# Optimization experiments

Measured on AMD Instinct MI355X. Metric: run time of the kernel, lower is better.

## Reference

```python
import math
import jax, jax.numpy as jnp
from jax import lax

D_MODEL = 1024
BATCH = 8
SEQ = 2048
DEPTH = 4
DEC_BATCH = 128
DEC_SEQ = 8
PAST_LEN = 8192

N_MIXERS = 3
N_ATTN_LAYERS = (DEPTH + 2) // 3
N_SSM_LAYERS = (DEPTH + 1) // 3
N_POOL_LAYERS = DEPTH // 3

HEAD_DIM = 64
N_HEADS = D_MODEL // HEAD_DIM
N_KV_HEADS = 4
GQA_GROUP = N_HEADS // N_KV_HEADS
WINDOW = 128
BLOCK_Q = 128
Q_DIM = N_HEADS * HEAD_DIM
KV_DIM = N_KV_HEADS * HEAD_DIM
QKV_DIM = Q_DIM + 2 * KV_DIM
REL_BUCKETS = 32
REL_MAX_DIST = 128

D_INNER = 2 * D_MODEL
SSM_HEAD_DIM = 64
SSM_HEADS = D_INNER // SSM_HEAD_DIM
SSM_GROUPS = 4
SSM_HEADS_PER_GROUP = SSM_HEADS // SSM_GROUPS
D_STATE = 128
CONV_WIDTH = 4
CONV_DIM = D_INNER + 2 * SSM_GROUPS * D_STATE
SSM_IN_DIM = D_INNER + CONV_DIM + SSM_HEADS
SSD_CHUNK = 128
RMS_EPS = 1e-5

POOL_WINDOWS = (2, 4, 8, 16)
POOL_GROUPS = len(POOL_WINDOWS)
POOL_GROUP_DIM = D_MODEL // POOL_GROUPS
POOL_STATE_LEN = max(POOL_WINDOWS) - 1

D_FF = -(-8 * D_MODEL // (3 * 256)) * 256

DEEPNORM_ALPHA = (2 * DEPTH) ** 0.25
DEEPNORM_BETA = (8 * DEPTH) ** -0.25
LN_EPS = 1e-5


def _layer_norm(x, g, b):
    xf = x.astype(jnp.float32)
    mu = xf.mean(-1, keepdims=True)
    var = jnp.square(xf - mu).mean(-1, keepdims=True)
    return (xf - mu) * lax.rsqrt(var + LN_EPS) * g + b


def _swiglu(x, wg, wu, wd):
    return (jax.nn.silu(x @ wg) * (x @ wu)) @ wd


def _t5_bucket(dist):
    n = jnp.maximum(dist, 0)
    max_exact = REL_BUCKETS // 2
    nf = jnp.maximum(n, 1).astype(jnp.float32)
    large = max_exact + (jnp.log(nf / max_exact) / math.log(REL_MAX_DIST / max_exact)
                         * (REL_BUCKETS - max_exact)).astype(jnp.int32)
    large = jnp.minimum(large, REL_BUCKETS - 1)
    return jnp.where(n < max_exact, n, large)


def _qkv(x, w_qkv, b_qkv):
    h = x @ w_qkv + b_qkv
    lead = x.shape[:-1]
    q = h[..., :Q_DIM].reshape(*lead, N_KV_HEADS, GQA_GROUP, HEAD_DIM)
    k = h[..., Q_DIM:Q_DIM + KV_DIM].reshape(*lead, N_KV_HEADS, HEAD_DIM)
    v = h[..., Q_DIM + KV_DIM:].reshape(*lead, N_KV_HEADS, HEAD_DIM)
    return q, k, v


def _sink_attention(q, k, v, dist, valid, rel_bias, sinks):
    s = jnp.einsum('...qkgd,...skd->...kgqs', q, k).astype(jnp.float32) * (HEAD_DIM ** -0.5)
    bias = rel_bias.astype(jnp.float32)[_t5_bucket(dist)]
    bias = jnp.moveaxis(bias, -1, 0).reshape(N_KV_HEADS, GQA_GROUP, *dist.shape)
    s = jnp.where(valid, s + bias, -jnp.inf)
    sink = sinks.astype(jnp.float32).reshape(N_KV_HEADS, GQA_GROUP, 1, 1)
    m = jnp.maximum(s.max(-1, keepdims=True), sink)
    p = jnp.exp(s - m)
    w = p / (p.sum(-1, keepdims=True) + jnp.exp(sink - m))
    return jnp.einsum('...kgqs,...skd->...qkgd', w, v.astype(jnp.float32))


def _swa_prompt(x, w_qkv, b_qkv, w_o, b_o, sinks, rel_bias):
    b, l, _ = x.shape
    nb = l // BLOCK_Q
    q, k, v = _qkv(x, w_qkv, b_qkv)
    qb = q.reshape(b, nb, BLOCK_Q, N_KV_HEADS, GQA_GROUP, HEAD_DIM)

    def band(t):
        tb = t.reshape(b, nb, BLOCK_Q, N_KV_HEADS, HEAD_DIM)
        prev = jnp.concatenate([jnp.zeros_like(tb[:, :1]), tb[:, :-1]], axis=1)
        return jnp.concatenate([prev, tb], axis=2)

    qi = jnp.arange(BLOCK_Q, dtype=jnp.int32)
    si = jnp.arange(2 * BLOCK_Q, dtype=jnp.int32)
    dist = qi[:, None] + BLOCK_Q - si[None, :]
    kpos = jnp.arange(nb, dtype=jnp.int32)[:, None] * BLOCK_Q + si[None, :] - BLOCK_Q
    valid = (dist >= 0) & (dist < WINDOW) & (kpos[:, None, :] >= 0)
    o = _sink_attention(qb, band(k), band(v), dist, valid[:, None, None], rel_bias, sinks)
    y = o.reshape(b, l, Q_DIM) @ w_o + b_o
    return y, k[:, -WINDOW:], v[:, -WINDOW:]


def _swa_sample(x, k_buf, v_buf, start, w_qkv, b_qkv, w_o, b_o, sinks, rel_bias):
    b, l, _ = x.shape
    q, k, v = _qkv(x, w_qkv, b_qkv)
    k_all = jnp.concatenate([k_buf.astype(k.dtype), k], axis=1)
    v_all = jnp.concatenate([v_buf.astype(v.dtype), v], axis=1)
    qpos = start + jnp.arange(l, dtype=jnp.int32)
    kpos = start - WINDOW + jnp.arange(WINDOW + l, dtype=jnp.int32)
    dist = qpos[:, None] - kpos[None, :]
    valid = (dist >= 0) & (dist < WINDOW)
    o = _sink_attention(q, k_all, v_all, dist, valid, rel_bias, sinks)
    y = o.reshape(b, l, Q_DIM) @ w_o + b_o
    return y, k_all[:, -WINDOW:], v_all[:, -WINDOW:]


def _ssd_scan(x, dt, a, bm, cm, h0, chunk):
    b, l = x.shape[:2]
    nc = l // chunk

    def to_chunks(t):
        return jnp.moveaxis(t.astype(jnp.float32).reshape(b, nc, chunk, *t.shape[2:]), 1, 0)

    causal = jnp.tril(jnp.ones((chunk, chunk), dtype=bool))[None, :, :, None, None]

    def step(h, inp):
        xc, dtc, bc, cc = inp
        acum = jnp.cumsum(dtc * a, axis=1)
        seg = acum[:, :, None] - acum[:, None, :]
        lmat = jnp.exp(jnp.where(causal, seg, -jnp.inf))
        cb = jnp.einsum('btgn,bsgn->btsg', cc, bc)
        w = cb[..., None] * lmat * dtc[:, None]
        y = jnp.einsum('btsgr,bsgrp->btgrp', w, xc)
        y = y + jnp.einsum('btgn,bgrpn->btgrp', cc, h) * jnp.exp(acum)[..., None]
        decay = jnp.exp(acum[:, -1:] - acum) * dtc
        h = h * jnp.exp(acum[:, -1])[..., None, None] + jnp.einsum('bsgn,bsgrp->bgrpn', bc, decay[..., None] * xc)
        return h, y

    h, ys = lax.scan(step, h0, (to_chunks(x), to_chunks(dt), to_chunks(bm), to_chunks(cm)))
    return jnp.moveaxis(ys, 0, 1).reshape(x.shape), h


def _mamba2(x, conv_state, ssm_state, w_in, conv_w, conv_b, dt_bias, a_log, d_skip, norm_w, w_out):
    b, l, _ = x.shape
    zxbcdt = x @ w_in
    z = zxbcdt[..., :D_INNER]
    xbc = zxbcdt[..., D_INNER:D_INNER + CONV_DIM]
    dt = zxbcdt[..., D_INNER + CONV_DIM:]
    xpad = jnp.concatenate([conv_state.astype(xbc.dtype), xbc], axis=1)
    conv = conv_b + sum(xpad[:, j:j + l] * conv_w[j] for j in range(CONV_WIDTH))
    xbc = jax.nn.silu(conv)
    gbn = SSM_GROUPS * D_STATE
    xs = xbc[..., :D_INNER].reshape(b, l, SSM_GROUPS, SSM_HEADS_PER_GROUP, SSM_HEAD_DIM)
    bm = xbc[..., D_INNER:D_INNER + gbn].reshape(b, l, SSM_GROUPS, D_STATE)
    cm = xbc[..., D_INNER + gbn:].reshape(b, l, SSM_GROUPS, D_STATE)
    dt = jax.nn.softplus(dt.astype(jnp.float32) + dt_bias).reshape(b, l, SSM_GROUPS, SSM_HEADS_PER_GROUP)
    a = -jnp.exp(a_log.astype(jnp.float32)).reshape(SSM_GROUPS, SSM_HEADS_PER_GROUP)
    h0 = ssm_state.astype(jnp.float32).reshape(b, SSM_GROUPS, SSM_HEADS_PER_GROUP, SSM_HEAD_DIM, D_STATE)
    y, h = _ssd_scan(xs, dt, a, bm, cm, h0, min(SSD_CHUNK, l))
    y = y + d_skip.reshape(SSM_GROUPS, SSM_HEADS_PER_GROUP, 1) * xs
    y = y.reshape(b, l, D_INNER) * jax.nn.silu(z.astype(jnp.float32))
    yg = y.reshape(b, l, SSM_GROUPS, D_INNER // SSM_GROUPS)
    yg = yg * lax.rsqrt(jnp.mean(yg * yg, -1, keepdims=True) + RMS_EPS)
    y = yg.reshape(b, l, D_INNER) * norm_w
    new_h = h.reshape(b, SSM_HEADS, SSM_HEAD_DIM, D_STATE)
    return y @ w_out, xpad[:, -(CONV_WIDTH - 1):], new_h


def _pool_mixer(x, prefix, start, pool_w, pool_scale):
    b, l, _ = x.shape
    xf = x.astype(jnp.float32)
    xp = jnp.concatenate([prefix.astype(jnp.float32), xf], axis=1)
    cs = jnp.concatenate([jnp.zeros((b, 1, D_MODEL), jnp.float32), jnp.cumsum(xp, axis=1)], axis=1)
    hi = cs[:, POOL_STATE_LEN + 1:]
    pos = start + jnp.arange(l, dtype=jnp.int32)
    outs = []
    for g, w in enumerate(POOL_WINDOWS):
        sl = slice(g * POOL_GROUP_DIM, (g + 1) * POOL_GROUP_DIM)
        lo = cs[:, POOL_STATE_LEN + 1 - w:POOL_STATE_LEN + 1 - w + l, sl]
        cnt = jnp.minimum(pos + 1, w).astype(jnp.float32)[None, :, None]
        diff = (hi[..., sl] - lo) / cnt - xf[..., sl]
        outs.append(diff @ pool_w[g])
    y = jnp.concatenate(outs, axis=-1) * pool_scale
    return y, xp[:, -POOL_STATE_LEN:]


def setup_inputs(seed: int = 0) -> dict:
    key = jax.random.key(seed)
    ks = iter(jax.random.split(key, 32))

    def nrm(shape, scale):
        return jax.random.normal(next(ks), shape, jnp.float32) * scale

    def unif(shape, lo, hi):
        return jax.random.uniform(next(ks), shape, jnp.float32, lo, hi)

    beta = DEEPNORM_BETA
    x_prompt = nrm((BATCH, SEQ, D_MODEL), 1.0)
    x_sample = nrm((DEC_BATCH, DEC_SEQ, D_MODEL), 1.0)
    cache_k = nrm((N_ATTN_LAYERS, DEC_BATCH, WINDOW, N_KV_HEADS, HEAD_DIM), 1.0)
    cache_v = nrm((N_ATTN_LAYERS, DEC_BATCH, WINDOW, N_KV_HEADS, HEAD_DIM), beta)
    state_conv = nrm((N_SSM_LAYERS, DEC_BATCH, CONV_WIDTH - 1, CONV_DIM), 1.0)
    state_ssm = nrm((N_SSM_LAYERS, DEC_BATCH, SSM_HEADS, SSM_HEAD_DIM, D_STATE), 0.1)
    state_pool = nrm((N_POOL_LAYERS, DEC_BATCH, POOL_STATE_LEN, D_MODEL), 1.0)
    rel_bias = nrm((REL_BUCKETS, N_HEADS), 0.5)
    w_qk = nrm((N_ATTN_LAYERS, D_MODEL, Q_DIM + KV_DIM), D_MODEL ** -0.5)
    w_v = nrm((N_ATTN_LAYERS, D_MODEL, KV_DIM), D_MODEL ** -0.5 * beta)
    attn_w_qkv = jnp.concatenate([w_qk, w_v], axis=-1)
# ... rest of the reference not shown
```

## Files before the change

### kernel.hip

```cpp
#include <hip/hip_runtime.h>
#include <cstdio>
#include <cstdint>

#define LAS __attribute__((address_space(3)))
#define GAS __attribute__((address_space(1)))
typedef unsigned short bf16_t;
typedef short bf16x8 __attribute__((ext_vector_type(8)));
typedef float f32x4 __attribute__((ext_vector_type(4)));
typedef float f32x2 __attribute__((ext_vector_type(2)));
typedef unsigned u32x4 __attribute__((ext_vector_type(4)));
typedef unsigned u32x2 __attribute__((ext_vector_type(2)));

constexpr int D = 1024;
constexpr int PB = 8, PL = 2048, MP = PB * PL;
constexpr int SB = 128, SL = 8, MS = SB * SL;
constexpr int M = MP + MS;
constexpr int NKV = 4, HD = 64, NHQ = 16, WIN = 128;
constexpr int QKV_N = 1536, KCOL = 1024, VCOL = 1280;
constexpr int FF = 2816, GU_N = 2 * FF;
constexpr int DI = 2048, CONV_D = 3072, SSM_IN = 5152, SSM_INP = 5376, SH = 32, SP = 64, SN = 128;
constexpr int XBC_COL = 2048, DT_COL = 5120;
constexpr int DEPTH = 4;
constexpr float LN_EPS = 1e-5f, RMS_EPS = 1e-5f;
constexpr float ALPHA = 1.6817928305074290f;
// ... 425 lines not shown
        }
#pragma unroll
    for (int rg = 0; rg < 4; ++rg) {
        u32x2 w0, w1;
        w0.x = pk2(o0[4 * rg] * inv, o0[4 * rg + 1] * inv); w0.y = pk2(o0[4 * rg + 2] * inv, o0[4 * rg + 3] * inv);
        w1.x = pk2(o1[4 * rg] * inv, o1[4 * rg + 1] * inv); w1.y = pk2(o1[4 * rg + 2] * inv, o1[4 * rg + 3] * inv);
        *(u32x2*)(orow + 8 * rg + 4 * h) = w0; *(u32x2*)(orow + 32 + 8 * rg + 4 * h) = w1;
    }
}

__device__ __forceinline__ void phase_attn(const bf16_t* QKV, bf16_t* O, const float* ck, const float* cv, const float* rel_bias, const float* sinks,
                                           float* kS, float* vS, LAS unsigned char* lds, int tid, int wave, int lane) {
    LAS float* tbl = (LAS float*)(lds + AT_TBL);
    LAS bf16_t* Ks = (LAS bf16_t*)(lds + AT_K);
    LAS bf16_t* Vts = (LAS bf16_t*)(lds + AT_V);
    for (int i = tid; i < 16 * 192; i += NTHREADS) { const int hd = i / 192, dist = (i - hd * 192) - 31; tbl[i] = (dist >= 0 && dist < WIN) ? rel_bias[t5_bucket(dist) * NHQ + hd] : -INFINITY; }
    const int l31 = lane & 31, h = lane >> 5;
    for (int u = blockIdx.x; u < 1024; u += gridDim.x) {
        __syncthreads();
        if (u < 512) {
            const int kv = u & 3, qb = (u >> 2) & 15, b = u >> 6;
            const int prow0 = b * PL + qb * 128 - 128;
#pragma unroll
            for (int i = 0; i < 4; ++i) { const int pi = tid + NTHREADS * i, r = pi >> 3, c = pi & 7;
                u32x4 v = {0u, 0u, 0u, 0u};
                if (qb > 0 || r >= 128) v = *(const u32x4*)(QKV + (size_t)(prow0 + r) * QKV_N + KCOL + kv * HD + c * 8);
                *(LAS u32x4*)(Ks + r * AT_KSTR + c * 8) = v; }
#pragma unroll
            for (int i = 0; i < 2; ++i) { const int task = tid + NTHREADS * i, kp = task >> 3, dc = task & 7;
                u32x4 v0 = {0u, 0u, 0u, 0u}, v1 = v0;
                if (qb > 0 || kp >= 64) { const bf16_t* vp = QKV + (size_t)(prow0 + 2 * kp) * QKV_N + VCOL + kv * HD + dc * 8; v0 = *(const u32x4*)vp; v1 = *(const u32x4*)(vp + QKV_N); }
                LAS unsigned* d = (LAS unsigned*)(Vts + (dc * 8) * AT_VSTR + 2 * kp);
                d[0 * (AT_VSTR / 2)] = (v0.x & 0xffffu) | (v1.x << 16); d[1 * (AT_VSTR / 2)] = (v0.x >> 16) | (v1.x & 0xffff0000u);
                d[2 * (AT_VSTR / 2)] = (v0.y & 0xffffu) | (v1.y << 16); d[3 * (AT_VSTR / 2)] = (v0.y >> 16) | (v1.y & 0xffff0000u);
                d[4 * (AT_VSTR / 2)] = (v0.z & 0xffffu) | (v1.z << 16); d[5 * (AT_VSTR / 2)] = (v0.z >> 16) | (v1.z & 0xffff0000u);
                d[6 * (AT_VSTR / 2)] = (v0.w & 0xffffu) | (v1.w << 16); d[7 * (AT_VSTR / 2)] = (v0.w >> 16) | (v1.w & 0xffff0000u); }
            __syncthreads();
            const int g = wave >> 1, qh = wave & 1, head = kv * 4 + g;
            const float sink = sinks[head];
#pragma unroll 1
            for (int sbk = 0; sbk < 2; ++sbk) {
                const int q0 = qh * 64 + sbk * 32;
                const size_t row = (size_t)b * PL + qb * 128 + q0 + l31;
                bf16x8 qf[4];
#pragma unroll
                for (int ds = 0; ds < 4; ++ds) qf[ds] = *(const bf16x8*)(QKV + row * QKV_N + head * HD + 16 * ds + 8 * h);
                attn_sub(Ks, Vts, tbl + head * 192, qf, q0, q0 + l31 + 128, qb == 0 ? 128 : 0, sink, O + row * D + head * HD, lane);
            }
        } else {
            const int us = u - 512, kv = us & 3, b = us >> 2;
            for (int pi = tid; pi < 160 * 8; pi += NTHREADS) { const int r = pi >> 3, c = pi & 7;
                u32x4 kw = {0u, 0u, 0u, 0u}, v0 = kw;
                if (r < WIN) { const size_t src = ((size_t)(b * WIN + r) * NKV + kv) * HD + c * 8;
                    const f32x4 a = *(const f32x4*)(ck + src), a2 = *(const f32x4*)(ck + src + 4), e = *(const f32x4*)(cv + src), e2 = *(const f32x4*)(cv + src + 4);
                    kw.x = pk2(a[0], a[1]); kw.y = pk2(a[2], a[3]); kw.z = pk2(a2[0], a2[1]); kw.w = pk2(a2[2], a2[3]);
                    v0.x = pk2(e[0], e[1]); v0.y = pk2(e[2], e[3]); v0.z = pk2(e2[0], e2[1]); v0.w = pk2(e2[2], e2[3]);
                    if (r >= SL) { const size_t dst = ((size_t)(b * WIN + r - SL) * NKV + kv) * HD + c * 8;
                        *(f32x4*)(kS + dst) = a; *(f32x4*)(kS + dst + 4) = a2; *(f32x4*)(vS + dst) = e; *(f32x4*)(vS + dst + 4) = e2; }
                } else if (r < WIN + SL) { const bf16_t* p = QKV + (size_t)(MP + b * SL + (r - WIN)) * QKV_N + kv * HD + c * 8; kw = *(const u32x4*)(p + KCOL); v0 = *(const u32x4*)(p + VCOL); }
                *(LAS u32x4*)(Ks + r * AT_KSTR + c * 8) = kw;
                LAS bf16_t* d = Vts + (c * 8) * AT_VSTR + r;
                d[0 * AT_VSTR] = (bf16_t)(v0.x & 0xffffu); d[1 * AT_VSTR] = (bf16_t)(v0.x >> 16); d[2 * AT_VSTR] = (bf16_t)(v0.y & 0xffffu); d[3 * AT_VSTR] = (bf16_t)(v0.y >> 16);
                d[4 * AT_VSTR] = (bf16_t)(v0.z & 0xffffu); d[5 * AT_VSTR] = (bf16_t)(v0.z >> 16); d[6 * AT_VSTR] = (bf16_t)(v0.w & 0xffffu); d[7 * AT_VSTR] = (bf16_t)(v0.w >> 16); }
            __syncthreads();
            if (wave == 0) {
                const int g = l31 >> 3, si = l31 & 7, head = kv * 4 + g;
                const size_t row = (size_t)MP + b * SL + si;
                bf16x8 qf[4];
#pragma unroll
                for (int ds = 0; ds < 4; ++ds) qf[ds] = *(const bf16x8*)(QKV + row * QKV_N + head * HD + 16 * ds + 8 * h);
                attn_sub(Ks, Vts, tbl + head * 192, qf, 0, 128 + si, 0, sinks[head], O + row * D + head * HD, lane);
            }
        }
    }
}

constexpr int SS_PT = 136;
constexpr int SS_BRM = 0, SS_CRM = 128 * SS_PT * 2, SS_BT = 2 * 128 * SS_PT * 2, SS_XT = 3 * 128 * SS_PT * 2, SS_H = SS_XT + 64 * SS_PT * 2, SS_F = SS_H + 64 * SS_PT * 2, SS_END = SS_F + 4 * 128 * 4;
static_assert(SS_END <= RING_BYTES, "SSD LDS");

template <int NS, int HALF, bool ROWS>
__device__ __forceinline__ void conv4(const u32x4 (&raw)[NS + 3], const float* conv_w, const float* conv_b, int cc, LAS bf16_t* rm, unsigned (&qT)[4][NS / 2]) {
    const f32x4 w0 = *(const f32x4*)(conv_w + cc), w1 = *(const f32x4*)(conv_w + CONV_D + cc), w2 = *(const f32x4*)(conv_w + 2 * CONV_D + cc), w3 = *(const f32x4*)(conv_w + 3 * CONV_D + cc), cb = *(const f32x4*)(conv_b + cc);
#define UNPK4(dst, q) do { const unsigned a_ = HALF ? q.z : q.x, b_ = HALF ? q.w : q.y; dst[0] = bflo(a_); dst[1] = bfhi(a_); dst[2] = bflo(b_); dst[3] = bfhi(b_); } while (0)
    f32x4 r0, r1, r2, r3, prev;
    UNPK4(r0, raw[0]); UNPK4(r1, raw[1]); UNPK4(r2, raw[2]);
#pragma unroll
    for (int i = 0; i < NS; ++i) {
        UNPK4(r3, raw[i + 3]);
        f32x4 v = cb + w0 * r0 + w1 * r1 + w2 * r2 + w3 * r3;
        v[0] = silu_f(v[0]); v[1] = silu_f(v[1]); v[2] = silu_f(v[2]); v[3] = silu_f(v[3]);
        r0 = r1; r1 = r2; r2 = r3;
        if (ROWS) { u32x2 q; q.x = pk2(v[0], v[1]); q.y = pk2(v[2], v[3]); *(LAS u32x2*)(rm + i * SS_PT) = q; }
        if (i & 1) { qT[0][i >> 1] = pk2(prev[0], v[0]); qT[1][i >> 1] = pk2(prev[1], v[1]); qT[2][i >> 1] = pk2(prev[2], v[2]); qT[3][i >> 1] = pk2(prev[3], v[3]); } else prev = v;
    }
#undef UNPK4
}
__device__ __forceinline__ void ssd_prompt_unit(KP P, LAS unsigned char* lds, int b, int h, int tid_in, int wave, int lane_in) {
    int tid = tid_in, lane = lane_in;
    const bf16_t* ZX = (const bf16_t*)(P->ws + WS_ZX); bf16_t* Y = (bf16_t*)(P->ws + WS_Y);
    const float* conv_w = P->in[14]; const float* conv_b = P->in[15];
    LAS bf16_t* Brm = (LAS bf16_t*)(lds + SS_BRM); LAS bf16_t* Crm = (LAS bf16_t*)(lds + SS_CRM); LAS bf16_t* Bt = (LAS bf16_t*)(lds + SS_BT);
    LAS bf16_t* Xt = (LAS bf16_t*)(lds + SS_XT); LAS bf16_t* Hs = (LAS bf16_t*)(lds + SS_H);
    LAS float* dtv = (LAS float*)(lds + SS_F); LAS float* acum = dtv + 128; LAS float* ea = acum + 128; LAS float* dec = ea + 128;
    const int g = h >> 3;
    const int tt = wave >> 1, pt = wave & 1;
    const float a = -__expf(P->in[17][h]), dtb = P->in[16][h], Dh = P->in[18][h];
    const size_t row0 = (size_t)b * PL;
    for (int i = tid; i < 64 * SS_PT / 2; i += NTHREADS) ((LAS unsigned*)Hs)[i] = 0u;
    f32x16 hacc = {0.f, 0.f, 0.f, 0.f, 0.f, 0.f, 0.f, 0.f, 0.f, 0.f, 0.f, 0.f, 0.f, 0.f, 0.f, 0.f};
#pragma unroll 1
    for (int c = 0; c < PL / 128; ++c) {
        const size_t rowc = row0 + (size_t)c * 128;
        asm volatile("" : "+v"(tid), "+v"(lane));
        const int l31 = lane & 31, hh = lane >> 5;
        {
            const int cg = tid & 31, seg = tid >> 5, isC = cg >> 4, n0 = (cg & 15) * 8;
            const int cc = DI + isC * 512 + g * 128 + n0;
            const bf16_t* src = ZX + (rowc + seg * 8) * SSM_INP + XBC_COL + cc;
            const int xcg = tid & 7, xs2 = tid >> 3, p0 = xcg * 8;
            const int xcc = h * 64 + p0;
            const bf16_t* xsrc = ZX + (rowc + xs2 * 2) * SSM_INP + XBC_COL + xcc;
            u32x4 raw[11], xraw[5];
#pragma unroll
            for (int i = 0; i < 11; ++i) raw[i] = (c == 0 && seg == 0 && i < 3) ? (u32x4){0u, 0u, 0u, 0u} : *(const u32x4*)(src + (ptrdiff_t)(i - 3) * SSM_INP);
#pragma unroll
            for (int i = 0; i < 5; ++i) xraw[i] = (c == 0 && xs2 * 2 - 3 + i < 0) ? (u32x4){0u, 0u, 0u, 0u} : *(const u32x4*)(xsrc + (ptrdiff_t)(i - 3) * SSM_INP);
            LAS bf16_t* rm = (isC ? Crm : Brm) + (seg * 8) * SS_PT + n0;
            unsigned qT[4][4];
            conv4<8, 0, true>(raw, conv_w, conv_b, cc, rm, qT);
            if (!isC) {
#pragma unroll
                for (int j = 0; j < 4; ++j) *(LAS u32x4*)(Bt + (n0 + j) * SS_PT + seg * 8) = (u32x4){qT[j][0], qT[j][1], qT[j][2], qT[j][3]};
            }
            __builtin_amdgcn_sched_barrier(0);
            conv4<8, 1, true>(raw, conv_w, conv_b, cc + 4, rm + 4, qT);
            if (!isC) {
#pragma unroll
                for (int j = 0; j < 4; ++j) *(LAS u32x4*)(Bt + (n0 + 4 + j) * SS_PT + seg * 8) = (u32x4){qT[j][0], qT[j][1], qT[j][2], qT[j][3]};
            }
            __builtin_amdgcn_sched_barrier(0);
            unsigned qx[4][1];
            conv4<2, 0, false>(xraw, conv_w, conv_b, xcc, nullptr, qx);
#pragma unroll
            for (int j = 0; j < 4; ++j) *(LAS unsigned*)(Xt + (p0 + j) * SS_PT + xs2 * 2) = qx[j][0];
            conv4<2, 1, false>(xraw, conv_w, conv_b, xcc + 4, nullptr, qx);
#pragma unroll
            for (int j = 0; j < 4; ++j) *(LAS unsigned*)(Xt + (p0 + 4 + j) * SS_PT + xs2 * 2) = qx[j][0];
        }
        if (wave == 0) {
            const float r0 = bf1(ZX[(rowc + 2 * lane) * SSM_INP + DT_COL + h]) + dtb, r1 = bf1(ZX[(rowc + 2 * lane + 1) * SSM_INP + DT_COL + h]) + dtb;
            const float d0 = r0 > 20.f ? r0 : log1pf(__expf(r0)), d1 = r1 > 20.f ? r1 : log1pf(__expf(r1));
            const float c0 = d0 * a, c1 = c0 + d1 * a;
            float inc = c1;
#pragma unroll
            for (int o2 = 1; o2 < 64; o2 <<= 1) { const float v = __shfl_up(inc, o2); if (lane >= o2) inc += v; }
            const float pre = inc - c1, a0 = pre + c0, a1 = pre + c1;
            const float tot = __shfl(inc, 63);
            dtv[2 * lane] = d0; dtv[2 * lane + 1] = d1; acum[2 * lane] = a0; acum[2 * lane + 1] = a1;
            ea[2 * lane] = __expf(a0); ea[2 * lane + 1] = __expf(a1);
            dec[2 * lane] = __expf(tot - a0) * d0; dec[2 * lane + 1] = __expf(tot - a1) * d1;
        }
        __syncthreads();
        const int tcol = 32 * tt + l31;
        const float acum_t = acum[tcol];
        f32x16 yA = {0.f, 0.f, 0.f, 0.f, 0.f, 0.f, 0.f, 0.f, 0.f, 0.f, 0.f, 0.f, 0.f, 0.f, 0.f, 0.f}, yB = yA;
#pragma unroll 1
        for (int st = 0; st <= tt; ++st) {
            f32x16 gacc = {0.f, 0.f, 0.f, 0.f, 0.f, 0.f, 0.f, 0.f, 0.f, 0.f, 0.f, 0.f, 0.f, 0.f, 0.f, 0.f};
#pragma unroll
            for (int ks = 0; ks < 8; ++ks) {
                const bf16x8 av = *(const LAS bf16x8*)(Brm + (32 * st + l31) * SS_PT + 16 * ks + 8 * hh);
                const bf16x8 bv = *(const LAS bf16x8*)(Crm + tcol * SS_PT + 16 * ks + 8 * hh);
                gacc = __builtin_amdgcn_mfma_f32_32x32x16_bf16(av, bv, gacc, 0, 0, 0);
            }
            float wv[16];
#pragma unroll
            for (int rg = 0; rg < 4; ++rg) {
                const int s0 = 32 * st + 8 * rg + 4 * hh;
                const f32x4 as = *(const LAS f32x4*)(acum + s0), ds = *(const LAS f32x4*)(dtv + s0);
#pragma unroll
                for (int e = 0; e < 4; ++e) { const float v = gacc[4 * rg + e] * __expf(acum_t - as[e]) * ds[e]; wv[4 * rg + e] = (s0 + e <= tcol) ? v : 0.f; }
            }
#pragma unroll
            for (int s2 = 0; s2 < 2; ++s2) {
                u32x4 pw; pw.x = pk2(wv[8 * s2 + 0], wv[8 * s2 + 1]); pw.y = pk2(wv[8 * s2 + 2], wv[8 * s2 + 3]); pw.z = pk2(wv[8 * s2 + 4], wv[8 * s2 + 5]); pw.w = pk2(wv[8 * s2 + 6], wv[8 * s2 + 7]);
                const LAS bf16_t* xp = Xt + (32 * pt + l31) * SS_PT + 32 * st + 16 * s2 + 4 * hh;
                const u32x2 lo = *(const LAS u32x2*)xp, hi = *(const LAS u32x2*)(xp + 8); const u32x4 xw = {lo.x, lo.y, hi.x, hi.y};
                yA = __builtin_amdgcn_mfma_f32_32x32x16_bf16(__builtin_bit_cast(bf16x8, pw), __builtin_bit_cast(bf16x8, xw), yA, 0, 0, 0);
            }
        }
#pragma unroll
        for (int ks = 0; ks < 8; ++ks) {
            const bf16x8 av = *(const LAS bf16x8*)(Crm + tcol * SS_PT + 16 * ks + 8 * hh);
            const bf16x8 bv = *(const LAS bf16x8*)(Hs + (32 * pt + l31) * SS_PT + 16 * ks + 8 * hh);
            yB = __builtin_amdgcn_mfma_f32_32x32x16_bf16(av, bv, yB, 0, 0, 0);
        }
        {
            const int pcol = 32 * pt + l31;
            bf16_t* yo = Y + rowc * DI + h * 64 + pcol;
#pragma unroll
            for (int rg = 0; rg < 4; ++rg) {
                const int t0 = 32 * tt + 8 * rg + 4 * hh;
                const f32x4 ev = *(const LAS f32x4*)(ea + t0);
                const u32x2 xw = *(const LAS u32x2*)(Xt + pcol * SS_PT + t0);
                const float x0 = bflo(xw.x), x1 = bfhi(xw.x), x2 = bflo(xw.y), x3 = bfhi(xw.y);
                yo[(size_t)(t0 + 0) * DI] = (bf16_t)f2bf(yA[4 * rg + 0] + ev[0] * yB[4 * rg + 0] + Dh * x0);
                yo[(size_t)(t0 + 1) * DI] = (bf16_t)f2bf(yA[4 * rg + 1] + ev[1] * yB[4 * rg + 1] + Dh * x1);
                yo[(size_t)(t0 + 2) * DI] = (bf16_t)f2bf(yA[4 * rg + 2] + ev[2] * yB[4 * rg + 2] + Dh * x2);
                yo[(size_t)(t0 + 3) * DI] = (bf16_t)f2bf(yA[4 * rg + 3] + ev[3] * yB[4 * rg + 3] + Dh * x3);
            }
        }
        {
            const float eT = ea[127];
#pragma unroll
            for (int r = 0; r < 16; ++r) hacc[r] *= eT;
#pragma unroll
            for (int ks = 0; ks < 8; ++ks) {
                const bf16x8 av = *(const LAS bf16x8*)(Bt + (32 * tt + l31) * SS_PT + 16 * ks + 8 * hh);
                const u32x4 xw = *(const LAS u32x4*)(Xt + (32 * pt + l31) * SS_PT + 16 * ks + 8 * hh);
                const f32x4 d0 = *(const LAS f32x4*)(dec + 16 * ks + 8 * hh), d1 = *(const LAS f32x4*)(dec + 16 * ks + 8 * hh + 4);
                u32x4 bw; bw.x = pk2(bflo(xw.x) * d0[0], bfhi(xw.x) * d0[1]); bw.y = pk2(bflo(xw.y) * d0[2], bfhi(xw.y) * d0[3]);
                bw.z = pk2(bflo(xw.z) * d1[0], bfhi(xw.z) * d1[1]); bw.w = pk2(bflo(xw.w) * d1[2], bfhi(xw.w) * d1[3]);
                hacc = __builtin_amdgcn_mfma_f32_32x32x16_bf16(av, __builtin_bit_cast(bf16x8, bw), hacc, 0, 0, 0);
            }
        }
        __syncthreads();
#pragma unroll
        for (int rg = 0; rg < 4; ++rg) { u32x2 w; w.x = pk2(hacc[4 * rg], hacc[4 * rg + 1]); w.y = pk2(hacc[4 * rg + 2], hacc[4 * rg + 3]);
            *(LAS u32x2*)(Hs + (32 * pt + l31) * SS_PT + 32 * tt + 8 * rg + 4 * hh) = w; }
    }
    const int l31 = lane & 31, hh = lane >> 5;
    float* ho = P->out + O_SP + (((size_t)b * SH + h) * SP + 32 * pt + l31) * SN + 32 * tt + 4 * hh;
#pragma unroll
    for (int rg = 0; rg < 4; ++rg) *(f32x4*)(ho + 8 * rg) = (f32x4){hacc[4 * rg], hacc[4 * rg + 1], hacc[4 * rg + 2], hacc[4 * rg + 3]};
    __syncthreads();
}

__device__ __forceinline__ void ssd_sample_unit(KP P, LAS unsigned char* lds, int b, int h, int tid) {
    const bf16_t* ZX = (const bf16_t*)(P->ws + WS_ZX); bf16_t* Y = (bf16_t*)(P->ws + WS_Y);
    const float* conv_w = P->in[14]; const float* conv_b = P->in[15]; const float* st_conv = P->in[4]; const float* st_ssm = P->in[5];
    LAS float* xs = (LAS float*)lds;
    LAS float* Bs = xs + SL * 64;
    LAS float* Cs = Bs + SL * 128;
    LAS float* ys = Cs + SL * 128;
    LAS float* dts = ys + SL * 64;
    LAS float* dAs = dts + SL;
    const int p = tid >> 3, nb = tid & 7, g = h >> 3;
    const size_t row0 = (size_t)MP + b * SL;
    const float a = -__expf(P->in[17][h]), dtb = P->in[16][h], Dh = P->in[18][h];
    float hr[16];
    const size_t hoff = (((size_t)b * SH + h) * SP + p) * SN + nb * 16;
#pragma unroll
    for (int i = 0; i < 4; ++i) { const f32x4 v = *(const f32x4*)(st_ssm + hoff + 4 * i); hr[4 * i] = v[0]; hr[4 * i + 1] = v[1]; hr[4 * i + 2] = v[2]; hr[4 * i + 3] = v[3]; }
#pragma unroll
    for (int k = 0; k < 5; ++k) {
        const int idx = tid + NTHREADS * k, t = idx / 320, ch = idx - t * 320;
        const int cc = ch < 64 ? h * 64 + ch : (ch < 192 ? DI + g * 128 + (ch - 64) : DI + 512 + g * 128 + (ch - 192));
        float v = conv_b[cc];
#pragma unroll
        for (int j = 0; j < 4; ++j) {
            const int tt = t - 3 + j;
            const float r = (tt >= 0) ? bf1(ZX[(row0 + tt) * SSM_INP + XBC_COL + cc]) : st_conv[((size_t)b * 3 + (3 + tt)) * CONV_D + cc];
            v += conv_w[j * CONV_D + cc] * r;
        }
        v = silu_f(v);
        if (ch < 64) xs[t * 64 + ch] = v; else if (ch < 192) Bs[t * 128 + (ch - 64)] = v; else Cs[t * 128 + (ch - 192)] = v;
    }
    if (tid < SL) {
        const float raw = bf1(ZX[(row0 + tid) * SSM_INP + DT_COL + h]) + dtb;
        const float dtv = raw > 20.f ? raw : log1pf(__expf(raw));
        dts[tid] = dtv; dAs[tid] = __expf(dtv * a);
    }
    __syncthreads();
#pragma unroll
    for (int t = 0; t < SL; ++t) {
        const float dA = dAs[t], xv = xs[t * 64 + p], xdt = xv * dts[t];
        float acc = 0.f;
#pragma unroll
        for (int i = 0; i < 4; ++i) {
            const f32x4 Bv = *(const LAS f32x4*)(Bs + t * 128 + nb * 16 + 4 * i), Cv = *(const LAS f32x4*)(Cs + t * 128 + nb * 16 + 4 * i);
#pragma unroll
            for (int e = 0; e < 4; ++e) { hr[4 * i + e] = hr[4 * i + e] * dA + xdt * Bv[e]; acc += Cv[e] * hr[4 * i + e]; }
        }
        acc += __shfl_xor(acc, 1); acc += __shfl_xor(acc, 2); acc += __shfl_xor(acc, 4);
        if (nb == 0) ys[t * 64 + p] = acc + Dh * xv;
    }
    float* ho = P->out + O_SS + hoff;
#pragma unroll
    for (int i = 0; i < 4; ++i) *(f32x4*)(ho + 4 * i) = (f32x4){hr[4 * i], hr[4 * i + 1], hr[4 * i + 2], hr[4 * i + 3]};
    __syncthreads();
    if (tid < SL * 32) { const int t = tid >> 5, c2 = (tid & 31) * 2;
        *(unsigned*)(Y + (row0 + t) * DI + h * 64 + c2) = pk2(ys[t * 64 + c2], ys[t * 64 + c2 + 1]); }
    __syncthreads();
}

__device__ __forceinline__ void phase_ssd(KP P, LAS unsigned char* lds, int tid, int wave, int lane) {
    for (int u = blockIdx.x; u < PB * SH; u += gridDim.x) ssd_prompt_unit(P, lds, u >> 5, u & 31, tid, wave, lane);
    for (int u = blockIdx.x; u < SB * SH; u += gridDim.x) ssd_sample_unit(P, lds, u >> 5, u & 31, tid);
}

__device__ __forceinline__ void phase_gnorm(KP P, int gw, int NGW, int lane) {
    const bf16_t* ZX = (const bf16_t*)(P->ws + WS_ZX); bf16_t* Y = (bf16_t*)(P->ws + WS_Y); const float* nw = P->in[19];
    for (int u = gw; u < M * 4; u += NGW) {
        const int row = u >> 2, c = (u & 3) * 512 + lane * 8;
        const u32x4 yw = *(const u32x4*)(Y + (size_t)row * DI + c), zw = *(const u32x4*)(ZX + (size_t)row * SSM_INP + c);
        float v[8];
        v[0] = bflo(yw.x) * silu_f(bflo(zw.x)); v[1] = bfhi(yw.x) * silu_f(bfhi(zw.x)); v[2] = bflo(yw.y) * silu_f(bflo(zw.y)); v[3] = bfhi(yw.y) * silu_f(bfhi(zw.y));
        v[4] = bflo(yw.z) * silu_f(bflo(zw.z)); v[5] = bfhi(yw.z) * silu_f(bfhi(zw.z)); v[6] = bflo(yw.w) * silu_f(bflo(zw.w)); v[7] = bfhi(yw.w) * silu_f(bfhi(zw.w));
        float ss = 0.f;
#pragma unroll
        for (int e = 0; e < 8; ++e) ss += v[e] * v[e];
        const float r = 1.0f / sqrtf(wave_sum(ss) * (1.0f / 512.0f) + RMS_EPS);
        const f32x4 w0 = *(const f32x4*)(nw + c), w1 = *(const f32x4*)(nw + c + 4);
        u32x4 o; o.x = pk2(v[0] * r * w0[0], v[1] * r * w0[1]); o.y = pk2(v[2] * r * w0[2], v[3] * r * w0[3]); o.z = pk2(v[4] * r * w1[0], v[5] * r * w1[1]); o.w = pk2(v[6] * r * w1[2], v[7] * r * w1[3]);
        *(u32x4*)(Y + (size_t)row * DI + c) = o;
    }
}

__device__ __forceinline__ void phase_pooldiff(KP P, int gw, int NGW, int lane) {
    const float* XF = P->out; const float* spool = P->in[6]; bf16_t* DF = (bf16_t*)(P->ws + WS_DIFF);
    const int gt = gw * 64 + lane, NT = NGW * 64;
    for (int i = gt; i < M * 256; i += NT) {
        const int row = i >> 8, c4 = (i & 255) * 4, w = 2 << (c4 >> 8);
        f32x4 s = (f32x4){0.f, 0.f, 0.f, 0.f}; float cnt;
        const f32x4 x = *(const f32x4*)(XF + (size_t)row * D + c4);
        if (row < MP) { const int pos = row & (PL - 1); const int n = (pos + 1) < w ? (pos + 1) : w; cnt = (float)n;
            for (int j = 0; j < n; ++j) s += *(const f32x4*)(XF + (size_t)(row - j) * D + c4); }
        else { const int rs = row - MP, b = rs >> 3, si = rs & 7; cnt = (float)w;
            for (int j = 0; j < w; ++j) { const int r = 15 + si - j;
                s += (r >= 15) ? *(const f32x4*)(XF + (size_t)(MP + b * SL + r - 15) * D + c4) : *(const f32x4*)(spool + ((size_t)b * 15 + r) * D + c4); } }
        const f32x4 d = s / cnt - x;
        u32x2 o; o.x = pk2(d[0], d[1]); o.y = pk2(d[2], d[3]);
        *(u32x2*)(DF + (size_t)row * D + c4) = o;
    }
    for (int i = gt; i < PB * 15 * 256; i += NT) { const int c4 = (i & 255) * 4, r = (i >> 8) % 15, b = (i >> 8) / 15;
        *(f32x4*)(P->out + O_PP + ((size_t)b * 15 + r) * D + c4) = *(const f32x4*)(XF + (size_t)(b * PL + PL - 15 + r) * D + c4); }
    for (int i = gt; i < SB * 15 * 256; i += NT) { const int c4 = (i & 255) * 4, r = (i >> 8) % 15, b = (i >> 8) / 15;
        *(f32x4*)(P->out + O_PS + ((size_t)b * 15 + r) * D + c4) = (r < 7) ? *(const f32x4*)(spool + ((size_t)b * 15 + 8 + r) * D + c4) : *(const f32x4*)(XF + (size_t)(MP + b * SL + r - 7) * D + c4); }
}

typedef GAS unsigned gu32;
#define XB_TMO      128
#define XB_XCNT(j)  (256  + 64 * (j))
#define XB_XSUB(j)  (1280 + 64 * (j))
#define XB_XGEN(j)  (2304 + 64 * (j))
#define XB_TOP      3328
#define XB_TOPGEN   3392
#define XCD_BAR_WORDS 3456
#define XB_SPIN_CAP (1u << 18)
__device__ __forceinline__ unsigned xb_ld(unsigned* p)              { return __hip_atomic_load(p, __ATOMIC_RELAXED, __HIP_MEMORY_SCOPE_AGENT); }
__device__ __forceinline__ unsigned xb_add(unsigned* p, unsigned v) { return __hip_atomic_fetch_add(p, v, __ATOMIC_RELAXED, __HIP_MEMORY_SCOPE_AGENT); }
__device__ __forceinline__ unsigned xb_xcc_id() { return (unsigned)__builtin_amdgcn_s_getreg((3 << 11) | 20) & 0xFu; }
#define XB_SPIN(cond, bar) do { unsigned _sp = 0; while (cond) { __builtin_amdgcn_s_sleep(1); \
    if ((++_sp & 255u) == 0u) { if (xb_ld(&(bar)[XB_TMO])) break; if (_sp > XB_SPIN_CAP) { atomicAdd(&(bar)[XB_TMO], 1u); break; } } } } while (0)
struct XcdBarrier { unsigned* bar; unsigned x; volatile LAS unsigned* st; };
__device__ __forceinline__ XcdBarrier xcd_barrier_post(unsigned* bar, volatile LAS unsigned* st) {
    XcdBarrier b; b.bar = bar; b.x = xb_xcc_id(); b.st = st;
    if (threadIdx.x == 0) (void)xb_add(&bar[XB_XCNT(b.x)], 1u);
    return b;
}
__device__ __forceinline__ void xcd_barrier_complete(unsigned* bar, unsigned x, unsigned& nloc, unsigned& nx) {
    const unsigned G = gridDim.x * gridDim.y * gridDim.z;
    unsigned sum, cnt, mine, sp = 0u;
    for (;;) {
        sum = 0u; cnt = 0u; mine = 0u;
#pragma unroll
        for (unsigned j = 0; j < 16; ++j) { const unsigned c = xb_ld(&bar[XB_XCNT(j)]); sum += c; cnt += (c > 0u) ? 1u : 0u; mine = (j == x) ? c : mine; }
        if (sum == G) break;
        __builtin_amdgcn_s_sleep(1);
        if ((++sp & 255u) == 0u) { if (xb_ld(&bar[XB_TMO])) break; if (sp > XB_SPIN_CAP) { atomicAdd(&bar[XB_TMO], 1u); break; } }
    }
    nloc = mine > 0u ? mine : 1u; nx = cnt > 0u ? cnt : 1u;
}
__device__ __forceinline__ void xcd_barrier(const XcdBarrier& b) {
    asm volatile("s_waitcnt vmcnt(0)" ::: "memory");
    __syncthreads();
    if (threadIdx.x == 0) {
        unsigned* bar = b.bar;
        __builtin_amdgcn_s_waitcnt(0);
        unsigned nloc = b.st[0], nx = b.st[1];
        if (nloc == 0u) { xcd_barrier_complete(bar, b.x, nloc, nx); b.st[0] = nloc; b.st[1] = nx; }
        const unsigned old = xb_add(&bar[XB_XSUB(b.x)], 1u);
        const unsigned gen = old / nloc;
        if (old + 1u == (gen + 1u) * nloc) {
            __builtin_amdgcn_fence(__ATOMIC_RELEASE, "agent");
            asm volatile("s_waitcnt vmcnt(0)" ::: "memory");
            const unsigned og = xb_add(&bar[XB_TOP], 1u);
            const unsigned tg = og / nx;
            if (og + 1u == (tg + 1u) * nx) xb_add(&bar[XB_TOPGEN], 1u);
            else XB_SPIN(xb_ld(&bar[XB_TOPGEN]) == tg, bar);
            __builtin_amdgcn_fence(__ATOMIC_ACQUIRE, "agent");
            xb_add(&bar[XB_XGEN(b.x)], 1u);
            asm volatile("s_waitcnt vmcnt(0)" ::: "memory");
        } else {
            XB_SPIN(xb_ld(&bar[XB_XGEN(b.x)]) == gen, bar);
            __builtin_amdgcn_fence(__ATOMIC_ACQUIRE, "agent");
            asm volatile("s_waitcnt vmcnt(0)" ::: "memory");
        }
    }
    __syncthreads();
}

#ifndef MK_PER_PHASE
#define MK_PER_PHASE 0
#endif
constexpr int N_PHASES = 29;
enum { OP_PREP = 0, OP_GEMM_SIDE, OP_ATTN, OP_GEMM_RES, OP_LN, OP_GEMM_UP, OP_SSD, OP_GNORM, OP_DIFF };

__global__ void __launch_bounds__(NTHREADS, 2) fwd_kernel(Ptrs Parg) {
    extern __shared__ __attribute__((aligned(16))) unsigned char lds_raw[];
    LAS unsigned char* lds = (LAS unsigned char*)lds_raw;
    const int ph_lo = Parg.ph_lo, ph_hi = Parg.ph_hi;
    {
        const int tid0 = threadIdx.x;
        for (int u = tid0; u < (LDS_BYTES - RING_BYTES) / 4; u += NTHREADS) ((LAS unsigned*)(lds + RING_BYTES))[u] = 0u;
        __syncthreads();
        if (ph_hi - ph_lo > 1) { if (tid0 == 0) (void)xb_add(&((unsigned*)(Parg.ws + WS_CTL) + 4096)[XB_XCNT(xb_xcc_id())], 1u); }
    }
    bool probe_rep = false;
    for (int ph = ph_lo; ph < ph_hi; ++ph) {
        int tid = threadIdx.x; asm volatile("" : "+v"(tid));
        KP P = (KP)__builtin_amdgcn_kernarg_segment_ptr(); asm volatile("" : "+s"(P));
        int bx = blockIdx.x; asm volatile("" : "+s"(bx));
        const int lane = tid & 63, wave = __builtin_amdgcn_readfirstlane(tid >> 6);
        const int G = gridDim.x;
        const int vcu = (G % 8 == 0) ? (bx % 8) * (G / 8) + bx / 8 : bx;
        const int gw = vcu * NWAVES + wave, NGW = G * NWAVES;
        unsigned char* ws = P->ws;
        bf16_t* XB = (bf16_t*)(ws + WS_XB);
        float* Z = (float*)(ws + WS_Z);
        float* XF = P->out;
        int op = OP_PREP, L = 0, t = 0;
        if (ph > 0) {
            const int q = ph - 1; int sub;
            if (q < 7) { L = 0; sub = q; } else if (q < 15) { L = 1; sub = q - 7; } else if (q < 21) { L = 2; sub = q - 15; } else { L = 3; sub = q - 21; }
            const int kind = L == 1 ? 1 : (L == 2 ? 2 : 0);
            const int npre = kind == 0 ? 2 : (kind == 1 ? 3 : 1);
            if (sub < npre) { op = kind == 0 ? (sub == 0 ? OP_GEMM_SIDE : OP_ATTN) : (kind == 1 ? (sub == 0 ? OP_GEMM_SIDE : (sub == 1 ? OP_SSD : OP_GNORM)) : OP_DIFF); }
            else { t = sub - npre; op = (t == 0 || t == 3) ? OP_GEMM_RES : ((t == 1 || t == 4) ? OP_LN : OP_GEMM_UP); }
        }
        const int kind = L == 1 ? 1 : (L == 2 ? 2 : 0);
        const int j = L / 3;
#ifndef ONLY_OP
#define ONLY_OP -1
#endif
#define EN(o) (ONLY_OP < 0 || ONLY_OP == (o))
#ifndef PROBE_MASK
#define PROBE_MASK 0
#endif
        if (EN(OP_PREP) && op == OP_PREP) {
            phase_prep(P, lds, gw, NGW, wave, lane);
        } else if (EN(OP_GEMM_SIDE) && op == OP_GEMM_SIDE) {
            pg8::Gemm g; pg8::EpiBf16Side E;
            g.A = XB; g.M = M; g.K = D; g.lda = D; g.ldb = D; g.a_pn_bytes = 0;
            E.out = P->out; E.j = j;
            if (kind == 0) { g.Bt = (const bf16_t*)(ws + WS_WQKV) + (size_t)j * QKV_N * D; g.N = QKV_N; E.O = (bf16_t*)(ws + WS_QKV); E.bias = P->in[9] + j * QKV_N; E.mode = 0; }
            else { g.Bt = (const bf16_t*)(ws + WS_WIN); g.N = SSM_INP; E.O = (bf16_t*)(ws + WS_ZX); E.bias = nullptr; E.mode = 1; }
            pg8::StaticOrder S; S.init(M, g.N, G, bx);
            pg8::gemm_phase<pg8::EpiBf16Side, pg8::StaticOrder, true, true>(lds, g, S, E, tid);
        } else if (EN(OP_ATTN) && op == OP_ATTN) {
            phase_attn((const bf16_t*)(ws + WS_QKV), (bf16_t*)(ws + WS_O), P->in[2] + (size_t)j * SB * WIN * 256, P->in[3] + (size_t)j * SB * WIN * 256, P->in[7], P->in[12] + j * NHQ,
                       P->out + O_KS + (size_t)j * SB * WIN * 256, P->out + O_VS + (size_t)j * SB * WIN * 256, lds, tid, wave, lane);
        } else if (EN(OP_GEMM_RES) && op == OP_GEMM_RES) {
            pg8::Gemm g; pg8::EpiRes E;
            g.M = M; g.N = D; g.a_pn_bytes = 0;
            E.Z = Z; E.bias = nullptr; E.scale = nullptr;
            if (L == 0 && t == 0) { E.baseP = P->in[0]; E.baseS = P->in[1]; } else { E.baseP = XF; E.baseS = XF + (size_t)MP * D; }
            if (t == 3) { g.A = (const bf16_t*)(ws + WS_H); g.lda = FF; g.Bt = (const bf16_t*)(ws + WS_WD) + (size_t)L * D * FF; g.ldb = FF; g.K = FF; }
            else if (kind == 0) { g.A = (const bf16_t*)(ws + WS_O); g.lda = D; g.Bt = (const bf16_t*)(ws + WS_WO) + (size_t)j * D * D; g.ldb = D; g.K = D; E.bias = P->in[11] + j * D; }
            else if (kind == 1) { g.A = (const bf16_t*)(ws + WS_Y); g.lda = DI; g.Bt = (const bf16_t*)(ws + WS_WOUT); g.ldb = DI; g.K = DI; }
            else { g.A = (const bf16_t*)(ws + WS_DIFF); g.lda = D; g.Bt = (const bf16_t*)(ws + WS_WPOOL); g.ldb = 256; g.K = 256; g.a_pn_bytes = 512; E.scale = P->in[22]; }
            pg8::StaticOrder S; S.init(M, D, G, bx);
            pg8::gemm_phase<pg8::EpiRes, pg8::StaticOrder, true, true>(lds, g, S, E, tid);
        } else if (EN(OP_LN) && op == OP_LN) {
            const int which = (t == 1) ? 0 : 1;
            phase_ln(Z, P->in[26] + (size_t)(L * 2 + which) * D, P->in[27] + (size_t)(L * 2 + which) * D, XF, XB, gw, NGW, lane);
        } else if (EN(OP_GEMM_UP) && op == OP_GEMM_UP) {
            pg8::Gemm g; g.A = XB; g.Bt = (const bf16_t*)(ws + WS_WGU) + (size_t)L * GU_N * D; g.M = M; g.N = GU_N; g.K = D; g.lda = D; g.ldb = D; g.a_pn_bytes = 0;
            pg8::EpiSwiGLU E; E.O = (bf16_t*)(ws + WS_H); E.ldc = FF;
            pg8::StaticOrder S; S.init(M, GU_N, G, bx);
            pg8::gemm_phase<pg8::EpiSwiGLU, pg8::StaticOrder, true, true>(lds, g, S, E, tid);
        } else if (EN(OP_SSD) && op == OP_SSD) {
            phase_ssd(P, lds, tid, wave, lane);
        } else if (EN(OP_GNORM) && op == OP_GNORM) {
            phase_gnorm(P, gw, NGW, lane);
        } else if (EN(OP_DIFF) && op == OP_DIFF) {
            phase_pooldiff(P, gw, NGW, lane);
        }
        if (PROBE_MASK) { if (((PROBE_MASK >> op) & 1) && !probe_rep) { probe_rep = true; --ph; } else probe_rep = false; }
        if (ph + 1 < ph_hi) { XcdBarrier bar; bar.bar = (unsigned*)(P->ws + WS_CTL) + 4096; bar.x = xb_xcc_id(); bar.st = (volatile LAS unsigned*)(lds + MISC_OFF) + 8; xcd_barrier(bar); }
    }
}

extern "C" void kernel_launch(void* const* d_in, const int* in_sizes, int n_in, void* d_out, int out_size, void* d_ws, size_t ws_size, hipStream_t stream) {
    static int grid = 0;
    if (grid == 0) {
        if (n_in != 28 || out_size != (int)O_END || ws_size < WS_END) { fprintf(stderr, "kernel_launch: unexpected shapes (n_in %d, out %d, ws %zu)\n", n_in, out_size, ws_size); grid = -1; return; }
        int dev = 0, cus = 0;
        if (hipGetDevice(&dev) != hipSuccess || hipDeviceGetAttribute(&cus, hipDeviceAttributeMultiprocessorCount, dev) != hipSuccess) { grid = -1; return; }
        if (hipFuncSetAttribute((const void*)fwd_kernel, hipFuncAttributeMaxDynamicSharedMemorySize, LDS_BYTES) != hipSuccess) { fprintf(stderr, "kernel_launch: hipFuncSetAttribute failed\n"); grid = -1; return; }
        (void)hipGetLastError();
        grid = cus;
    }
    if (grid < 0) return;
    (void)hipMemsetAsync((char*)d_ws + WS_CTL, 0, CTL_ZERO_BYTES, stream);
    Ptrs a{};
    for (int i = 0; i < 28; ++i) a.in[i] = (const float*)d_in[i];
    a.out = (float*)d_out; a.ws = (unsigned char*)d_ws;
#if MK_PER_PHASE
    for (int ph = 0; ph < N_PHASES; ++ph) { a.ph_lo = ph; a.ph_hi = ph + 1; hipLaunchKernelGGL(fwd_kernel, dim3(grid), dim3(NTHREADS), LDS_BYTES, stream, a); }
#else
    a.ph_lo = 0; a.ph_hi = N_PHASES;
    hipLaunchKernelGGL(fwd_kernel, dim3(grid), dim3(NTHREADS), LDS_BYTES, stream, a);
#endif
}
```

Baseline: 3.110 ms.

## Use running window sums in pooling diff and batch loads in group norm

The prompt pooling-difference phase now walks 32-row segments per thread and keeps a sliding window sum, adding the new row and subtracting the one that leaves. Previously every row re-summed up to 16 previous rows. The sample path loads the 23 needed rows into registers once, computes all 8 outputs, and writes the new pool state from those same registers, which folds in a separate pass. The gated RMS-norm phase now issues four rows' loads before computing on them, to get more memory-level parallelism. The costs are more registers and less parallelism in the prompt path, since each thread now handles 32 rows.

```diff
diff --git a/kernel.hip b/kernel.hip
--- a/kernel.hip
+++ b/kernel.hip
@@ -751,42 +751,75 @@
 
 __device__ __forceinline__ void phase_gnorm(KP P, int gw, int NGW, int lane) {
     const bf16_t* ZX = (const bf16_t*)(P->ws + WS_ZX); bf16_t* Y = (bf16_t*)(P->ws + WS_Y); const float* nw = P->in[19];
-    for (int u = gw; u < M * 4; u += NGW) {
-        const int row = u >> 2, c = (u & 3) * 512 + lane * 8;
-        const u32x4 yw = *(const u32x4*)(Y + (size_t)row * DI + c), zw = *(const u32x4*)(ZX + (size_t)row * SSM_INP + c);
-        float v[8];
-        v[0] = bflo(yw.x) * silu_f(bflo(zw.x)); v[1] = bfhi(yw.x) * silu_f(bfhi(zw.x)); v[2] = bflo(yw.y) * silu_f(bflo(zw.y)); v[3] = bfhi(yw.y) * silu_f(bfhi(zw.y));
-        v[4] = bflo(yw.z) * silu_f(bflo(zw.z)); v[5] = bfhi(yw.z) * silu_f(bfhi(zw.z)); v[6] = bflo(yw.w) * silu_f(bflo(zw.w)); v[7] = bfhi(yw.w) * silu_f(bfhi(zw.w));
-        float ss = 0.f;
-#pragma unroll
-        for (int e = 0; e < 8; ++e) ss += v[e] * v[e];
-        const float r = 1.0f / sqrtf(wave_sum(ss) * (1.0f / 512.0f) + RMS_EPS);
-        const f32x4 w0 = *(const f32x4*)(nw + c), w1 = *(const f32x4*)(nw + c + 4);
-        u32x4 o; o.x = pk2(v[0] * r * w0[0], v[1] * r * w0[1]); o.y = pk2(v[2] * r * w0[2], v[3] * r * w0[3]); o.z = pk2(v[4] * r * w1[0], v[5] * r * w1[1]); o.w = pk2(v[6] * r * w1[2], v[7] * r * w1[3]);
-        *(u32x4*)(Y + (size_t)row * DI + c) = o;
+    for (int u0 = gw * 4; u0 < M * 4; u0 += NGW * 4) {
+        u32x4 yw[4], zw[4];
+#pragma unroll
+        for (int k = 0; k < 4; ++k) { const int u = u0 + k, row = u >> 2, c = (u & 3) * 512 + lane * 8; yw[k] = *(const u32x4*)(Y + (size_t)row * DI + c); zw[k] = *(const u32x4*)(ZX + (size_t)row * SSM_INP + c); }
+#pragma unroll
+        for (int k = 0; k < 4; ++k) {
+            const int u = u0 + k, row = u >> 2, c = (u & 3) * 512 + lane * 8;
+            float v[8];
+            v[0] = bflo(yw[k].x) * silu_f(bflo(zw[k].x)); v[1] = bfhi(yw[k].x) * silu_f(bfhi(zw[k].x)); v[2] = bflo(yw[k].y) * silu_f(bflo(zw[k].y)); v[3] = bfhi(yw[k].y) * silu_f(bfhi(zw[k].y));
+            v[4] = bflo(yw[k].z) * silu_f(bflo(zw[k].z)); v[5] = bfhi(yw[k].z) * silu_f(bfhi(zw[k].z)); v[6] = bflo(yw[k].w) * silu_f(bflo(zw[k].w)); v[7] = bfhi(yw[k].w) * silu_f(bfhi(zw[k].w));
+            float ss = 0.f;
+#pragma unroll
+            for (int e = 0; e < 8; ++e) ss += v[e] * v[e];
+            const float r = 1.0f / sqrtf(wave_sum(ss) * (1.0f / 512.0f) + RMS_EPS);
+            const f32x4 w0 = *(const f32x4*)(nw + c), w1 = *(const f32x4*)(nw + c + 4);
+            u32x4 o; o.x = pk2(v[0] * r * w0[0], v[1] * r * w0[1]); o.y = pk2(v[2] * r * w0[2], v[3] * r * w0[3]); o.z = pk2(v[4] * r * w1[0], v[5] * r * w1[1]); o.w = pk2(v[6] * r * w1[2], v[7] * r * w1[3]);
+            *(u32x4*)(Y + (size_t)row * DI + c) = o;
+        }
     }
 }
 
 __device__ __forceinline__ void phase_pooldiff(KP P, int gw, int NGW, int lane) {
     const float* XF = P->out; const float* spool = P->in[6]; bf16_t* DF = (bf16_t*)(P->ws + WS_DIFF);
     const int gt = gw * 64 + lane, NT = NGW * 64;
-    for (int i = gt; i < M * 256; i += NT) {
-        const int row = i >> 8, c4 = (i & 255) * 4, w = 2 << (c4 >> 8);
-        f32x4 s = (f32x4){0.f, 0.f, 0.f, 0.f}; float cnt;
-        const f32x4 x = *(const f32x4*)(XF + (size_t)row * D + c4);
-        if (row < MP) { const int pos = row & (PL - 1); const int n = (pos + 1) < w ? (pos + 1) : w; cnt = (float)n;
-            for (int j = 0; j < n; ++j) s += *(const f32x4*)(XF + (size_t)(row - j) * D + c4); }
-        else { const int rs = row - MP, b = rs >> 3, si = rs & 7; cnt = (float)w;
-            for (int j = 0; j < w; ++j) { const int r = 15 + si - j;
-                s += (r >= 15) ? *(const f32x4*)(XF + (size_t)(MP + b * SL + r - 15) * D + c4) : *(const f32x4*)(spool + ((size_t)b * 15 + r) * D + c4); } }
-        const f32x4 d = s / cnt - x;
-        u32x2 o; o.x = pk2(d[0], d[1]); o.y = pk2(d[2], d[3]);
-        *(u32x2*)(DF + (size_t)row * D + c4) = o;
+    for (int it = gt; it < (MP / 32) * 256; it += NT) {
+        const int c4 = (it & 255) * 4, seg = it >> 8, w = 2 << (c4 >> 8);
+        const int row0 = seg * 32, pos0 = row0 & (PL - 1);
+        const float* xp = XF + (size_t)row0 * D + c4;
+        f32x4 S = (f32x4){0.f, 0.f, 0.f, 0.f};
+        for (int j = 1; j < w; ++j) if (pos0 - j >= 0) S += *(const f32x4*)(xp - (ptrdiff_t)j * D);
+#pragma unroll 1
+        for (int i0 = 0; i0 < 32; i0 += 8) {
+            f32x4 xn[8], xo[8];
+#pragma unroll
+            for (int i = 0; i < 8; ++i) { xn[i] = *(const f32x4*)(xp + (size_t)(i0 + i) * D);
+                xo[i] = (pos0 + i0 + i - w + 1 >= 0) ? *(const f32x4*)(xp + (ptrdiff_t)(i0 + i - w + 1) * D) : (f32x4){0.f, 0.f, 0.f, 0.f}; }
+#pragma unroll
+            for (int i = 0; i < 8; ++i) {
+                const int pos = pos0 + i0 + i; const float cnt = (float)((pos + 1) < w ? (pos + 1) : w);
+                S += xn[i];
+                const f32x4 d = S / cnt - xn[i];
+                S -= xo[i];
+                u32x2 o; o.x = pk2(d[0], d[1]); o.y = pk2(d[2], d[3]);
+                *(u32x2*)(DF + (size_t)(row0 + i0 + i) * D + c4) = o;
+            }
+        }
+    }
+    for (int it = gt; it < SB * 256; it += NT) {
+        const int c4 = (it & 255) * 4, b = it >> 8, w = 2 << (c4 >> 8);
+        f32x4 xr[23];
+#pragma unroll
+        for (int r = 0; r < 15; ++r) xr[r] = *(const f32x4*)(spool + ((size_t)b * 15 + r) * D + c4);
+#pragma unroll
+        for (int r = 0; r < 8; ++r) xr[15 + r] = *(const f32x4*)(XF + (size_t)(MP + b * SL + r) * D + c4);
+        const float inv = 1.0f / (float)w;
+#pragma unroll
+        for (int i = 0; i < 8; ++i) {
+            f32x4 s = xr[15 + i];
+#pragma unroll
+            for (int j = 1; j < 16; ++j) if (j < w) s += xr[15 + i - j];
+            const f32x4 d = s * inv - xr[15 + i];
+            u32x2 o; o.x = pk2(d[0], d[1]); o.y = pk2(d[2], d[3]);
+            *(u32x2*)(DF + (size_t)(MP + b * SL + i) * D + c4) = o;
+        }
+#pragma unroll
+        for (int r = 0; r < 15; ++r) *(f32x4*)(P->out + O_PS + ((size_t)b * 15 + r) * D + c4) = xr[8 + r];
     }
     for (int i = gt; i < PB * 15 * 256; i += NT) { const int c4 = (i & 255) * 4, r = (i >> 8) % 15, b = (i >> 8) / 15;
         *(f32x4*)(P->out + O_PP + ((size_t)b * 15 + r) * D + c4) = *(const f32x4*)(XF + (size_t)(b * PL + PL - 15 + r) * D + c4); }
-    for (int i = gt; i < SB * 15 * 256; i += NT) { const int c4 = (i & 255) * 4, r = (i >> 8) % 15, b = (i >> 8) / 15;
-        *(f32x4*)(P->out + O_PS + ((size_t)b * 15 + r) * D + c4) = (r < 7) ? *(const f32x4*)(spool + ((size_t)b * 15 + 8 + r) * D + c4) : *(const f32x4*)(XF + (size_t)(MP + b * SL + r - 7) * D + c4); }
 }
 
 typedef GAS unsigned gu32;
```

New measurement: 3.017 ms. 3.0% less time.
